# Performance work log

Measured on AMD Instinct MI355X. Metric: run time of the kernel, lower is better.

## Reference

```python
"""Hybrid parallel-head-group backbone block for a diffusion / flow-matching generator.

Inputs:
  x      (BATCH, SEQ, D_MODEL)      noisy latent tokens (flattened GRID_W-wide latent grid)
  c      (BATCH, D_MODEL)           per-sample conditioning vector (timestep + pooled condition)
  ctx    (BATCH, CTX_LEN, D_MODEL)  context tokens (un-noised prefix, no grid / no position)
  c_ctx  (D_MODEL,)                 learned constant conditioning vector for context tokens
  per-layer parameters stacked on a leading DEPTH axis.
Output:
  latent stream (BATCH, SEQ, D_MODEL) after DEPTH layers.

Each layer: adaLN-modulated pre-RMSNorm -> one combined input projection whose columns are
partitioned into four head groups (MLA attention, GQA attention with 2-D axial rotary,
chunked gMLP spatial gating, 2-D Fourier mixing), each branch multiplied by its own SiLU
gate path, concatenated and sent through one output projection, added to the residual with
the adaLN gate. Context tokens run through the same weights (modulated by c_ctx) and read
only context; latent tokens read latent + context keys in one softmax.
"""
import jax, jax.numpy as jnp
from jax import lax

D_MODEL = 1024
BATCH = 16
SEQ = 2048
DEPTH = 2

GRID_W = 64
CTX_LEN = 256
BRANCH_W = D_MODEL // 4
D_MIX = 4 * BRANCH_W

MLA_V_DIM = 64
MLA_HEADS = BRANCH_W // MLA_V_DIM
MLA_NOPE_DIM = 64
MLA_ROPE_DIM = 32
MLA_QK_DIM = MLA_NOPE_DIM + MLA_ROPE_DIM
MLA_Q_RANK = 192
MLA_KV_RANK = 128

GQA_HEAD_DIM = 64
GQA_HEADS = BRANCH_W // GQA_HEAD_DIM
GQA_KV_HEADS = GQA_HEADS // 2

CHUNK = 128
CM_GROUPS = 4
CM_GDIM = BRANCH_W // CM_GROUPS

FNET_GROUPS = 4

Q_BLOCK = 128
ROPE_THETA = 10000.0
EPS = 1e-6

IN_SPLITS = (
    MLA_Q_RANK, MLA_KV_RANK, MLA_ROPE_DIM, BRANCH_W,
    GQA_HEADS * GQA_HEAD_DIM, GQA_KV_HEADS * GQA_HEAD_DIM, GQA_KV_HEADS * GQA_HEAD_DIM, BRANCH_W,
    BRANCH_W, BRANCH_W, BRANCH_W,
    BRANCH_W, BRANCH_W,
)
IN_WIDTH = sum(IN_SPLITS)
SPLIT_IDX = tuple(sum(IN_SPLITS[: i + 1]) for i in range(len(IN_SPLITS) - 1))


def rmsnorm(x, g):
    xf = x.astype(jnp.float32)
    y = xf * lax.rsqrt(jnp.mean(xf * xf, axis=-1, keepdims=True) + EPS)
    return (y * g.astype(jnp.float32)).astype(x.dtype)


def layernorm(x, g, b):
    xf = x.astype(jnp.float32)
    mu = jnp.mean(xf, axis=-1, keepdims=True)
    var = jnp.mean(jnp.square(xf - mu), axis=-1, keepdims=True)
    y = (xf - mu) * lax.rsqrt(var + EPS)
    return (y * g.astype(jnp.float32) + b.astype(jnp.float32)).astype(x.dtype)


def rope_1d(x, pos):
    d = x.shape[-1]
    inv = ROPE_THETA ** (-jnp.arange(0, d, 2, dtype=jnp.float32) / d)
    ang = pos.astype(jnp.float32)[:, None] * inv[None, :]
    cos = jnp.concatenate([jnp.cos(ang), jnp.cos(ang)], -1)[:, None, :]
    sin = jnp.concatenate([jnp.sin(ang), jnp.sin(ang)], -1)[:, None, :]
    xf = x.astype(jnp.float32)
    rot = jnp.concatenate([-xf[..., d // 2:], xf[..., : d // 2]], -1)
    return (xf * cos + rot * sin).astype(x.dtype)


def axial_rope(x, row, col):
    half = x.shape[-1] // 2
    return jnp.concatenate([rope_1d(x[..., :half], row), rope_1d(x[..., half:], col)], -1)


def attend(q, k, v):
    B, S, H, dk = q.shape
    Hk, dv = k.shape[2], v.shape[-1]
    G = H // Hk
    scale = dk ** -0.5
    nb = S // Q_BLOCK
    qb = q.reshape(B, nb, Q_BLOCK, Hk, G, dk).transpose(1, 0, 2, 3, 4, 5)

    def block(qblk):
        s = jnp.einsum("bqkgd,blkd->bkgql", qblk, k).astype(jnp.float32) * scale
        pr = jax.nn.softmax(s, axis=-1).astype(v.dtype)
        return jnp.einsum("bkgql,blkd->bqkgd", pr, v)

    out = lax.map(block, qb)
    return out.transpose(1, 0, 2, 3, 4, 5).reshape(B, S, H * dv)


def attn_features(parts, p, row, col):
    cq, ckv, kr = parts[0], parts[1], parts[2]
    q2, k2, v2 = parts[4], parts[5], parts[6]
    B, S, _ = cq.shape
    q1 = (rmsnorm(cq, p["mla_q_norm"]) @ p["mla_w_uq"]).reshape(B, S, MLA_HEADS, MLA_QK_DIM)
    kv = (rmsnorm(ckv, p["mla_kv_norm"]) @ p["mla_w_ukv"]).reshape(B, S, MLA_HEADS, MLA_NOPE_DIM + MLA_V_DIM)
    k_nope, v1 = kv[..., :MLA_NOPE_DIM], kv[..., MLA_NOPE_DIM:]
    k_rope = jnp.broadcast_to(kr[:, :, None, :], (B, S, MLA_HEADS, MLA_ROPE_DIM))
    k1 = jnp.concatenate([k_nope, k_rope], -1)
    q1 = rmsnorm(q1, p["mla_qn"])
    k1 = rmsnorm(k1, p["mla_kn"])
    q2 = rmsnorm(q2.reshape(B, S, GQA_HEADS, GQA_HEAD_DIM), p["gqa_qn"])
    k2 = rmsnorm(k2.reshape(B, S, GQA_KV_HEADS, GQA_HEAD_DIM), p["gqa_kn"])
    v2 = v2.reshape(B, S, GQA_KV_HEADS, GQA_HEAD_DIM)
    if row is not None:
        q1 = jnp.concatenate([q1[..., :MLA_NOPE_DIM], axial_rope(q1[..., MLA_NOPE_DIM:], row, col)], -1)
        k1 = jnp.concatenate([k1[..., :MLA_NOPE_DIM], axial_rope(k1[..., MLA_NOPE_DIM:], row, col)], -1)
        q2 = axial_rope(q2, row, col)
        k2 = axial_rope(k2, row, col)
    return q1, k1, v1, q2, k2, v2


def chunk_mlp(u, v, p):
    B, S, W = v.shape
    vn = layernorm(v, p["cm_ln_g"], p["cm_ln_b"]).reshape(B, S // CHUNK, CHUNK, CM_GROUPS, CM_GDIM)
    s = jnp.einsum("gpq,bnqgc->bnpgc", p["cm_w_s"], vn) + p["cm_b_s"].T[:, :, None]
    return u * s.reshape(B, S, W)


def fourier(f, w_f):
    B, S, W = f.shape
    ff = f.astype(jnp.float32).reshape(B, S, FNET_GROUPS, W // FNET_GROUPS)
    y = jnp.fft.fft2(ff, axes=(1, 3), norm="ortho").real.astype(f.dtype).reshape(B, S, W)
    return y @ w_f


def merge(parts, att_a, att_b, p):
    ga, gb, u, vc, gc, f, gd = parts[3], parts[7], parts[8], parts[9], parts[10], parts[11], parts[12]
    ya = att_a * jax.nn.silu(ga)
    yb = att_b * jax.nn.silu(gb)
    yc = chunk_mlp(u, vc, p) * jax.nn.silu(gc)
    yd = fourier(f, p["fnet_w"]) * jax.nn.silu(gd)
    return jnp.concatenate([ya, yb, yc, yd], -1) @ p["w_out"]


def layer(x, ctx, c, c_ctx, p, row, col, update_ctx):
    sh, sc, gt = jnp.split(jax.nn.silu(c) @ p["w_mod"] + p["b_mod"], 3, axis=-1)
    shc, scc, gtc = jnp.split(jax.nn.silu(c_ctx) @ p["w_mod"] + p["b_mod"], 3, axis=-1)
    hx = rmsnorm(x, p["norm_g"]) * (1.0 + sc[:, None, :]) + sh[:, None, :]
    hc = rmsnorm(ctx, p["norm_g"]) * (1.0 + scc) + shc
    px = jnp.split(hx @ p["w_in"], SPLIT_IDX, axis=-1)
    pc = jnp.split(hc @ p["w_in"], SPLIT_IDX, axis=-1)
    qa_x, ka_x, va_x, qb_x, kb_x, vb_x = attn_features(px, p, row, col)
    qa_c, ka_c, va_c, qb_c, kb_c, vb_c = attn_features(pc, p, None, None)
    att_a = attend(qa_x, jnp.concatenate([ka_x, ka_c], 1), jnp.concatenate([va_x, va_c], 1))
    att_b = attend(qb_x, jnp.concatenate([kb_x, kb_c], 1), jnp.concatenate([vb_x, vb_c], 1))
    x_new = x + gt[:, None, :] * merge(px, att_a, att_b, p)
    if update_ctx:
        att_ac = attend(qa_c, ka_c, va_c)
        att_bc = attend(qb_c, kb_c, vb_c)
        ctx = ctx + gtc * merge(pc, att_ac, att_bc, p)
    return x_new, ctx


def setup_inputs(seed: int = 0) -> dict:
    key = jax.random.key(seed)
    ks = jax.random.split(key, 24)
    f32 = jnp.float32

    def nrm(k, shape, scale):
        return jax.random.normal(k, shape, f32) * scale

    def gain(k, shape):
        return 1.0 + 0.02 * jax.random.normal(k, shape, f32)

    L, D = DEPTH, D_MODEL
    return {
        "x": nrm(ks[0], (BATCH, SEQ, D), 1.0),
        "c": nrm(ks[1], (BATCH, D), 1.0),
        "ctx": nrm(ks[2], (BATCH, CTX_LEN, D), 1.0),
        "c_ctx": nrm(ks[3], (D,), 1.0),
        "norm_g": gain(ks[4], (L, D)),
        "w_mod": nrm(ks[5], (L, D, 3 * D), 0.5 * D ** -0.5),
        "b_mod": nrm(ks[6], (L, 3 * D), 0.02),
        "w_in": nrm(ks[7], (L, D, IN_WIDTH), D ** -0.5),
        "mla_q_norm": gain(ks[8], (L, MLA_Q_RANK)),
        "mla_w_uq": nrm(ks[9], (L, MLA_Q_RANK, MLA_HEADS * MLA_QK_DIM), MLA_Q_RANK ** -0.5),
        "mla_kv_norm": gain(ks[10], (L, MLA_KV_RANK)),
        "mla_w_ukv": nrm(ks[11], (L, MLA_KV_RANK, MLA_HEADS * (MLA_NOPE_DIM + MLA_V_DIM)), MLA_KV_RANK ** -0.5),
        "mla_qn": gain(ks[12], (L, MLA_QK_DIM)),
        "mla_kn": gain(ks[13], (L, MLA_QK_DIM)),
        "gqa_qn": gain(ks[14], (L, GQA_HEAD_DIM)),
        "gqa_kn": gain(ks[15], (L, GQA_HEAD_DIM)),
        "cm_ln_g": gain(ks[16], (L, BRANCH_W)),
        "cm_ln_b": nrm(ks[17], (L, BRANCH_W), 0.02),
        "cm_w_s": nrm(ks[18], (L, CM_GROUPS, CHUNK, CHUNK), CHUNK ** -0.5),
        "cm_b_s": gain(ks[19], (L, CM_GROUPS, CHUNK)),
        "fnet_w": nrm(ks[20], (L, BRANCH_W, BRANCH_W), BRANCH_W ** -0.5),
        "w_out": nrm(ks[21], (L, D_MIX, D), D_MIX ** -0.5),
    }


def reference(x, c, ctx, c_ctx, norm_g, w_mod, b_mod, w_in, mla_q_norm, mla_w_uq, mla_kv_norm,
              mla_w_ukv, mla_qn, mla_kn, gqa_qn, gqa_kn, cm_ln_g, cm_ln_b, cm_w_s, cm_b_s,
              fnet_w, w_out):
    S = x.shape[1]
    ROWS = S // GRID_W
    row = jnp.repeat(jnp.arange(ROWS, dtype=jnp.int32), GRID_W)
    col = jnp.tile(jnp.arange(GRID_W, dtype=jnp.int32), ROWS)
    for l in range(DEPTH):
        p = dict(norm_g=norm_g[l], w_mod=w_mod[l], b_mod=b_mod[l], w_in=w_in[l],
                 mla_q_norm=mla_q_norm[l], mla_w_uq=mla_w_uq[l], mla_kv_norm=mla_kv_norm[l],
                 mla_w_ukv=mla_w_ukv[l], mla_qn=mla_qn[l], mla_kn=mla_kn[l],
                 gqa_qn=gqa_qn[l], gqa_kn=gqa_kn[l], cm_ln_g=cm_ln_g[l], cm_ln_b=cm_ln_b[l],
                 cm_w_s=cm_w_s[l], cm_b_s=cm_b_s[l], fnet_w=fnet_w[l], w_out=w_out[l])
        x, ctx = layer(x, ctx, c, c_ctx, p, row, col, l < DEPTH - 1)
    return x
```

## Files before the change

### kernel.hip

```cpp
#include <hip/hip_runtime.h>
#include <hip/hip_cooperative_groups.h>
#include <stdint.h>
#include <stdio.h>
namespace cg = cooperative_groups;

#ifndef PER_PHASE_LAUNCH
#define PER_PHASE_LAUNCH 0
#endif

#define DI __device__ __forceinline__
DI int otid() { int t = threadIdx.x; asm volatile("" : "+v"(t)); return t; }
typedef unsigned short bf16_t;
using bf16x8 = __attribute__((ext_vector_type(8))) short;
using f32x16 = __attribute__((ext_vector_type(16))) float;
using f32x4  = __attribute__((ext_vector_type(4))) float;
using f32x2  = __attribute__((ext_vector_type(2))) float;
using u32x4  = __attribute__((ext_vector_type(4))) unsigned;
using u32x2  = __attribute__((ext_vector_type(2))) unsigned;
typedef __bf16 bf16x2_t __attribute__((ext_vector_type(2)));

constexpr int NB = 16, SEQ = 2048, CL = 256, T = 2304, D = 1024, M = NB * T, NIN = 2656, NINP = 2816;
constexpr int O_CQ = 0, O_CKV = 192, O_KR = 320, O_GA = 352, O_Q2 = 608, O_K2 = 864, O_V2 = 992, O_GB = 1120,
              O_U = 1376, O_V = 1632, O_GC = 1888, O_F = 2144, O_GD = 2400;
constexpr int NTHR = 512;
// ... 45 lines not shown
DI unsigned cvtpk(float lo, float hi) { f32x2 v = {lo, hi}; bf16x2_t b = __builtin_convertvector(v, bf16x2_t); return __builtin_bit_cast(unsigned, b); }
DI float bflo(unsigned u) { return __uint_as_float(u << 16); }
DI float bfhi(unsigned u) { return __uint_as_float(u & 0xffff0000u); }
DI bf16_t f2bf(float f) { return (bf16_t)(cvtpk(f, 0.f) & 0xffffu); }
DI float silu(float x) { return x / (1.f + __expf(-x)); }
DI f32x4 unpack4(u32x2 v) { f32x4 r = {bflo(v.x), bfhi(v.x), bflo(v.y), bfhi(v.y)}; return r; }
DI u32x2 pack4(f32x4 v) { u32x2 r = {cvtpk(v[0], v[1]), cvtpk(v[2], v[3])}; return r; }
DI float dpp_f(float v, const int ctrl_sel) {
  const int i = __float_as_int(v); int r;
  if (ctrl_sel == 0) r = __builtin_amdgcn_update_dpp(0, i, 0xB1, 0xF, 0xF, true);
  else if (ctrl_sel == 1) r = __builtin_amdgcn_update_dpp(0, i, 0x4E, 0xF, 0xF, true);
  else if (ctrl_sel == 2) r = __builtin_amdgcn_update_dpp(0, i, 0x124, 0xF, 0xF, true);
  else r = __builtin_amdgcn_update_dpp(0, i, 0x128, 0xF, 0xF, true);
  return __int_as_float(r);
}
DI float red16(float v) { v += dpp_f(v, 0); v += dpp_f(v, 1); v += dpp_f(v, 2); v += dpp_f(v, 3); return v; }
DI float red64(float v) { v = red16(v); v += __shfl_xor(v, 16); v += __shfl_xor(v, 32); return v; }
#define MFMA32(a, b, c) __builtin_amdgcn_mfma_f32_32x32x16_bf16((a), (b), (c), 0, 0, 0)


#define XB_TMO      128
#define XB_XCNT(j)  (256  + 64 * (j))
#define XB_XSUB(j)  (1280 + 64 * (j))
#define XB_XGEN(j)  (2304 + 64 * (j))
#define XB_TOP      3328
#define XB_TOPGEN   3392
#define XCD_BAR_WORDS 3456
#define XB_SPIN_CAP (1u << 22)
#define LAS __attribute__((address_space(3)))
DI unsigned xb_ld(unsigned* p)              { return __hip_atomic_load(p, __ATOMIC_RELAXED, __HIP_MEMORY_SCOPE_AGENT); }
DI unsigned xb_add(unsigned* p, unsigned v) { return __hip_atomic_fetch_add(p, v, __ATOMIC_RELAXED, __HIP_MEMORY_SCOPE_AGENT); }
DI unsigned xb_xcc_id() { return (unsigned)__builtin_amdgcn_s_getreg((3 << 11) | 20) & 0xFu; }
#define XB_SPIN(cond, bar) do { unsigned _sp = 0; while (cond) { __builtin_amdgcn_s_sleep(1); \
    if ((++_sp & 255u) == 0u) { if (xb_ld(&(bar)[XB_TMO])) break; if (_sp > XB_SPIN_CAP) { atomicAdd(&(bar)[XB_TMO], 1u); break; } } } } while (0)
struct XcdBarrier { unsigned* bar; unsigned x; volatile LAS unsigned* st; };
DI XcdBarrier xcd_barrier_post(unsigned* bar, volatile LAS unsigned* st) {
  XcdBarrier b; b.bar = bar; b.x = xb_xcc_id(); b.st = st;
  if (threadIdx.x == 0) (void)xb_add(&bar[XB_XCNT(b.x)], 1u);
  return b;
}
DI void xcd_barrier_complete(unsigned* bar, unsigned x, unsigned& nloc, unsigned& nx) {
  const unsigned G = gridDim.x * gridDim.y * gridDim.z;
  unsigned sum, cnt, mine, sp = 0u;
  for (;;) {
    sum = 0u; cnt = 0u; mine = 0u;
#pragma unroll
    for (unsigned j = 0; j < 16; ++j) { const unsigned c = xb_ld(&bar[XB_XCNT(j)]); sum += c; cnt += (c > 0u) ? 1u : 0u; mine = (j == x) ? c : mine; }
    if (sum == G) break;
    __builtin_amdgcn_s_sleep(1);
    if ((++sp & 255u) == 0u) { if (xb_ld(&bar[XB_TMO])) break; if (sp > XB_SPIN_CAP) { atomicAdd(&bar[XB_TMO], 1u); break; } }
  }
  nloc = mine > 0u ? mine : 1u; nx = cnt > 0u ? cnt : 1u;
}
DI void xcd_barrier(const XcdBarrier& b) {
  asm volatile("s_waitcnt vmcnt(0)" ::: "memory");
  __syncthreads();
  if (threadIdx.x == 0) {
    unsigned* bar = b.bar;
    __builtin_amdgcn_s_waitcnt(0);
    unsigned nloc = b.st[0], nx = b.st[1];
    if (nloc == 0u) { xcd_barrier_complete(bar, b.x, nloc, nx); b.st[0] = nloc; b.st[1] = nx; }
    const unsigned old = xb_add(&bar[XB_XSUB(b.x)], 1u);
    const unsigned gen = old / nloc;
    if (old + 1u == (gen + 1u) * nloc) {
      __builtin_amdgcn_fence(__ATOMIC_RELEASE, "agent");
      asm volatile("s_waitcnt vmcnt(0)" ::: "memory");
      const unsigned og = xb_add(&bar[XB_TOP], 1u);
      const unsigned tg = og / nx;
      if (og + 1u == (tg + 1u) * nx) xb_add(&bar[XB_TOPGEN], 1u);
      else XB_SPIN(xb_ld(&bar[XB_TOPGEN]) == tg, bar);
      __builtin_amdgcn_fence(__ATOMIC_ACQUIRE, "agent");
      xb_add(&bar[XB_XGEN(b.x)], 1u);
      asm volatile("s_waitcnt vmcnt(0)" ::: "memory");
    } else {
      XB_SPIN(xb_ld(&bar[XB_XGEN(b.x)]) == gen, bar);
      __builtin_amdgcn_fence(__ATOMIC_ACQUIRE, "agent");
      asm volatile("s_waitcnt vmcnt(0)" ::: "memory");
    }
  }
  __syncthreads();
}

template <class Epi>
DI void gemm_tile(const bf16_t* __restrict__ A, int lda, const bf16_t* __restrict__ Bt, int ldb, int K, char* lds, Epi epi) {
  const int tid_full = otid(); const int tid = tid_full & 255; lds += (tid_full >> 8) * HALF_LDS;
  const int lane = tid & 63, w = tid >> 6, l31 = lane & 31, h = lane >> 5;
  const int wr = w >> 1, wc = w & 1;
  const int lrow = tid >> 3, lch = (tid & 7) ^ ((tid >> 4) & 7);
  const bf16_t* ag = A + (size_t)lrow * lda + lch * 8;
  const bf16_t* bg = Bt + (size_t)lrow * ldb + lch * 8;
  const size_t a32 = (size_t)32 * lda, b32 = (size_t)32 * ldb;
  f32x16 acc[2][2];
#pragma unroll
  for (int i = 0; i < 2; ++i)
#pragma unroll
    for (int j = 0; j < 2; ++j)
#pragma unroll
      for (int e = 0; e < 16; ++e) acc[i][j][e] = 0.f;
  const int nk = K >> 6;
  const int rsw = (l31 >> 1) & 7;
  const int aoff = (wr * 64 + l31) * 128, boff = 16384 + (wc * 64 + l31) * 128;
  char* ldst = lds + tid * 16;
#define G_DMA(BUF, KT) { const int ko_ = (KT) * 64; char* nb_ = ldst + (BUF) * 32768; _Pragma("unroll") for (int i = 0; i < 4; ++i) { \
    __builtin_amdgcn_global_load_lds((const unsigned*)(ag + i * a32 + ko_), (__attribute__((address_space(3))) unsigned*)(nb_ + i * 4096), 16, 0, 0); \
    __builtin_amdgcn_global_load_lds((const unsigned*)(bg + i * b32 + ko_), (__attribute__((address_space(3))) unsigned*)(nb_ + 16384 + i * 4096), 16, 0, 0); } }
#define G_COMPUTE(BUF) { const char* cur = lds + (BUF) * 32768; bf16x8 af[2][2], bf[2][2]; \
    { const int off = ((0 + h) ^ rsw) << 4; _Pragma("unroll") for (int i = 0; i < 2; ++i) { af[0][i] = *(const bf16x8*)(cur + aoff + i * 4096 + off); bf[0][i] = *(const bf16x8*)(cur + boff + i * 4096 + off); } } \
    _Pragma("unroll") for (int ks = 0; ks < 4; ++ks) { \
      if (ks < 3) { const int off = ((2 * (ks + 1) + h) ^ rsw) << 4; _Pragma("unroll") for (int i = 0; i < 2; ++i) { af[(ks + 1) & 1][i] = *(const bf16x8*)(cur + aoff + i * 4096 + off); bf[(ks + 1) & 1][i] = *(const bf16x8*)(cur + boff + i * 4096 + off); } } \
      _Pragma("unroll") for (int i = 0; i < 2; ++i) _Pragma("unroll") for (int j = 0; j < 2; ++j) acc[i][j] = MFMA32(bf[ks & 1][j], af[ks & 1][i], acc[i][j]); } }
#define G_WAIT() { asm volatile("s_waitcnt vmcnt(0)" ::: "memory"); __syncthreads(); }
  G_DMA(0, 0);
  G_WAIT();
  for (int kt = 0; kt < nk; kt += 2) {
    if (kt + 1 < nk) G_DMA(1, kt + 1);
    G_COMPUTE(0);
    G_WAIT();
    if (kt + 1 < nk) {
      if (kt + 2 < nk) G_DMA(0, kt + 2);
      G_COMPUTE(1);
      G_WAIT();
    }
  }
#undef G_DMA
#undef G_COMPUTE
#undef G_WAIT
  float* ct = (float*)lds;
#pragma unroll
  for (int i = 0; i < 2; ++i)
#pragma unroll
    for (int j = 0; j < 2; ++j)
#pragma unroll
      for (int q = 0; q < 4; ++q) {
        f32x4 v = {acc[i][j][4 * q], acc[i][j][4 * q + 1], acc[i][j][4 * q + 2], acc[i][j][4 * q + 3]};
        *(f32x4*)(ct + (wr * 64 + i * 32 + l31) * 132 + wc * 64 + j * 32 + 8 * q + 4 * h) = v;
      }
  __syncthreads();
#pragma unroll 4
  for (int it = 0; it < 16; ++it) {
    const int idx = it * 256 + tid; const int row = idx >> 5, c4 = (idx & 31) * 4;
    f32x4 v = *(const f32x4*)(ct + row * 132 + c4);
    epi(row, c4, v);
  }
  __syncthreads();
}


DI int g8_lds_byte(int r, int c) { int st = (r >> 4) * 2 + (c >> 5), rr = r & 15, cc = c & 31, ob = rr * 64 + cc * 2; return st * 1024 + (ob ^ (((ob >> 9) & 1) << 5)); }
DI void g8_stage_rc(int b, int& R, int& C) { int st = b / 1024, sb = b % 1024, swz = sb ^ (((sb >> 9) & 1) << 5); R = (st >> 1) * 16 + swz / 64; C = (st & 1) * 32 + (swz % 64) / 2; }
template <class Epi>
DI void gemm256(const bf16_t* __restrict__ A, int lda, const bf16_t* __restrict__ Bt, int ldb, int K, char* lds, Epi epi) {
  constexpr int BK = 64, HALFR = 128, HTB = HALFR * BK * 2;
  const int tid = otid();
  const int wid = tid >> 6, lane = tid & 63, wr = wid >> 2, wc = wid & 3, fr = lane & 15, fq = lane >> 4;
  const int obs = (fr * 64 + fq * 16) ^ ((((fr * 64 + fq * 16) >> 9) & 1) << 5);
  const char* lrda = lds + wr * 8192 + obs; const char* lrdb = lds + 4 * HTB + wc * 4096 + obs;
  int sr0, sc0, sr1, sc1; g8_stage_rc(tid * 16, sr0, sc0); g8_stage_rc(tid * 16 + 8192, sr1, sc1);
  const unsigned oa0 = (unsigned)(sr0 * lda + sc0) * 2u, oa1 = (unsigned)(sr1 * lda + sc1) * 2u;
#define ob0 oa0
#define ob1 oa1
#define SA8(b, h) (lds + ((b) * 2 + (h)) * HTB)
#define SB8(b, h) (lds + (4 + (b) * 2 + (h)) * HTB)
#define STAGE_A(Pp, br, kt) { const char* g_ = (const char*)(A + (size_t)(br) * lda + (size_t)(kt) * BK); \
    __builtin_amdgcn_global_load_lds((const unsigned*)(g_ + oa0), (LAS unsigned*)((Pp) + tid * 16), 16, 0, 0); \
    __builtin_amdgcn_global_load_lds((const unsigned*)(g_ + oa1), (LAS unsigned*)((Pp) + tid * 16 + 8192), 16, 0, 0); }
#define STAGE_B(Pp, br, kt) { const char* g_ = (const char*)(Bt + (size_t)(br) * ldb + (size_t)(kt) * BK); \
    __builtin_amdgcn_global_load_lds((const unsigned*)(g_ + ob0), (LAS unsigned*)((Pp) + tid * 16), 16, 0, 0); \
    __builtin_amdgcn_global_load_lds((const unsigned*)(g_ + ob1), (LAS unsigned*)((Pp) + tid * 16 + 8192), 16, 0, 0); }
#define LDA8(dst, b, h) _Pragma("unroll") for (int m = 0; m < 4; ++m) _Pragma("unroll") for (int k = 0; k < 2; ++k) \
    dst[m][k] = *(const bf16x8*)(lrda + ((b) * 2 + (h)) * HTB + (2 * m + k) * 1024)
#define LDB8(dst, b, h) _Pragma("unroll") for (int n = 0; n < 2; ++n) _Pragma("unroll") for (int k = 0; k < 2; ++k) \
    dst[n][k] = *(const bf16x8*)(lrdb + ((b) * 2 + (h)) * HTB + (2 * n + k) * 1024)
#define MMA8(ai, bj, AT, BT) { __builtin_amdgcn_s_setprio(1); \
    _Pragma("unroll") for (int m = 0; m < 4; ++m) _Pragma("unroll") for (int n = 0; n < 2; ++n) _Pragma("unroll") for (int k = 0; k < 2; ++k) \
      acc[ai][bj][m][n] = __builtin_amdgcn_mfma_f32_16x16x32_bf16(AT[m][k], BT[n][k], acc[ai][bj][m][n], 0, 0, 0); \
    __builtin_amdgcn_s_setprio(0); }
#define WAIT_V(n) asm volatile("s_waitcnt vmcnt(" #n ")" ::: "memory")
#define WAIT_L(n) asm volatile("s_waitcnt lgkmcnt(" #n ")" ::: "memory")
#define BAR8 __builtin_amdgcn_s_barrier()
#define SCHED8 __builtin_amdgcn_sched_barrier(0)
  f32x4 acc[2][2][4][2];
#pragma unroll
  for (int a = 0; a < 2; ++a)
#pragma unroll
    for (int b = 0; b < 2; ++b)
#pragma unroll
      for (int m = 0; m < 4; ++m)
#pragma unroll
// ... 469 lines not shown
      __syncthreads();
      for (int e = tq; e < 17 * 512; e += 256) {
        const int i = e >> 9, k = (e & 511) + 512 * half;
        const float cv = (i < 16) ? p->c[i * 1024 + k] : p->c_ctx[k];
        sl[e] = silu(cv);
      }
      __syncthreads();
      const float* wp = p->w_mod + ((size_t)l * 1024 + 512 * half + kg * 64) * 3072 + n;
#pragma unroll 4
      for (int kk = 0; kk < 64; ++kk) {
        const float wv = wp[(size_t)kk * 3072];
#pragma unroll
        for (int i = 0; i < 17; ++i) acc[i] = fmaf(sl[i * 512 + kg * 64 + kk], wv, acc[i]);
      }
    }
    __syncthreads();
#pragma unroll
    for (int i = 0; i < 17; ++i) sl[(kg * 17 + i) * 32 + cn] = acc[i];
    __syncthreads();
    for (int e = tq; e < 17 * 32; e += 256) {
      const int i = e >> 5, c2 = e & 31;
      float s = 0.f;
#pragma unroll
      for (int g = 0; g < 8; ++g) s += sl[(g * 17 + i) * 32 + c2];
      const int nn = (it % 96) * 32 + c2;
      mod[((size_t)l * 17 + i) * 3072 + nn] = s + p->b_mod[l * 3072 + nn];
    }
    __syncthreads();
  }
}

DI void phase_norm(KP p, int l) {
  unsigned char* ws = p->ws; asm volatile("" : "+s"(ws));
  const float* xl = (l == 0) ? p->x : p->out;
  const float* xc = (l == 0) ? p->ctx : (const float*)(ws + WS_CTX1);
  const float* g = p->norm_g + l * 1024;
  const float* mod = (const float*)(ws + WS_MOD) + (size_t)l * 17 * 3072;
  bf16_t* hx = (bf16_t*)(ws + WS_R1);
  const int tid = otid(); const int lane = tid & 63;
  const int gw = blockIdx.x * (NTHR / 64) + (tid >> 6), nw = gridDim.x * (NTHR / 64);
  const int rpw = (M + nw - 1) / nw;
  int cur_mod = -1;
  f32x4 G[4], SH[4];
#pragma unroll 2
  for (int r = gw * rpw; r < min(M, (gw + 1) * rpw); ++r) {
    const int b = r / T, t = r % T;
    const float* src = (t < SEQ) ? xl + ((size_t)b * SEQ + t) * 1024 : xc + ((size_t)b * CL + (t - SEQ)) * 1024;
    const int mrow = (t < SEQ) ? b : 16;
    if (mrow != cur_mod) {
      cur_mod = mrow;
      const float* mr = mod + (size_t)mrow * 3072;
#pragma unroll
      for (int i = 0; i < 4; ++i) {
        const int k = i * 256 + lane * 4;
        const f32x4 gg = *(const f32x4*)(g + k), sc = *(const f32x4*)(mr + 1024 + k);
        SH[i] = *(const f32x4*)(mr + k);
#pragma unroll
        for (int e = 0; e < 4; ++e) G[i][e] = gg[e] * (1.f + sc[e]);
      }
    }
    f32x4 v[4]; float ss = 0.f;
#pragma unroll
    for (int i = 0; i < 4; ++i) { v[i] = *(const f32x4*)(src + i * 256 + lane * 4); ss += v[i][0] * v[i][0] + v[i][1] * v[i][1] + v[i][2] * v[i][2] + v[i][3] * v[i][3]; }
    ss = red64(ss);
    const float rstd = rsqrtf(ss * (1.f / 1024.f) + 1e-6f);
#pragma unroll
    for (int i = 0; i < 4; ++i) {
      const int k = i * 256 + lane * 4;
      f32x4 o;
#pragma unroll
      for (int e = 0; e < 4; ++e) o[e] = v[i][e] * rstd * G[i][e] + SH[i][e];
      *(u32x2*)(hx + (size_t)r * 1024 + k) = pack4(o);
    }
  }
}

DI void phase_inproj(KP p, int l, char* lds) {
  unsigned char* ws = p->ws; asm volatile("" : "+s"(ws));
  const bf16_t* hx = (const bf16_t*)(ws + WS_R1);
  const bf16_t* wt = (const bf16_t*)(ws + WS_WIN) + (size_t)l * NINP * 1024;
  bf16_t* P = (bf16_t*)(ws + WS_P);
  const int xcd = blockIdx.x & 7, lb = blockIdx.x >> 3, nlb = gridDim.x >> 3, hb = __builtin_amdgcn_readfirstlane(otid() >> 8);
  constexpr int NBIG = 18 * 10;
  for (int j = lb; j < NBIG + 18; j += nlb) {
    if (j < NBIG) {
      int mloc, ntile;
      if (j < 144) { mloc = (j % 72) >> 2; ntile = (j / 72) * 4 + (j & 3); } else { const int j2 = j - 144; mloc = j2 >> 1; ntile = 8 + (j2 & 1); }
      const int mt = 18 * xcd + mloc;
      if (l == 1 && (mt % 9) == 8 && !(ntile == 0 || ntile == 1 || ntile == 3 || ntile == 4)) continue;
      const int m0 = mt * 256, n0 = ntile * 256;
      gemm256(hx + (size_t)m0 * 1024, 1024, wt + (size_t)n0 * 1024, 1024, 1024, lds, [&](int m, int n, f32x4 v) {
        __builtin_nontemporal_store(pack4(v), (u32x2*)(P + (size_t)(m0 + m) * NIN + n0 + n));
      });
    } else {
      const int mt = 36 * xcd + 2 * (j - NBIG) + hb;
      if (l == 1 && (mt % 18) >= 16) continue;
      const int m0 = mt * 128;
      gemm_tile(hx + (size_t)m0 * 1024, 1024, wt + (size_t)2560 * 1024, 1024, 1024, lds, [&](int m, int n, f32x4 v) {
        if (2560 + n < NIN) __builtin_nontemporal_store(pack4(v), (u32x2*)(P + (size_t)(m0 + m) * NIN + 2560 + n));
      });
    }
  }
}

DI void rope4(f32x4& v, int u, const float sg, const float* cs) {
#pragma unroll
  for (int e = 0; e < 4; ++e) {
    const float xp = __shfl_xor(v[e], 4);
    v[e] = v[e] * cs[2 * e] + sg * xp * cs[2 * e + 1];
  }
}
DI void rope2(float& a, float& b, const float sg, const f32x4 cs) {
  const float ap = __shfl_xor(a, 4), bp = __shfl_xor(b, 4);
  a = a * cs[0] + sg * ap * cs[1];
  b = b * cs[2] + sg * bp * cs[3];
}

DI void phase_feat_a(KP p, int l, char* lds) {
  unsigned char* ws = p->ws; asm volatile("" : "+s"(ws));
  const bf16_t* P = (const bf16_t*)(ws + WS_P);
  bf16_t* cqn = (bf16_t*)(ws + WS_R1 + R1_CQN);
  bf16_t* ckvn = (bf16_t*)(ws + WS_R1 + R1_CKVN);
  bf16_t* QB = (bf16_t*)(ws + WS_QB); bf16_t* KB = (bf16_t*)(ws + WS_KB); bf16_t* VBT = (bf16_t*)(ws + WS_VBT);
  bf16_t* vnT = (bf16_t*)(ws + WS_VNT);
  const float* rg = (const float*)(ws + WS_ROPG);
  const int tid = otid(); const int lane = tid & 63, u = lane & 15, sub = lane >> 4;
  const int gw = blockIdx.x * (NTHR / 64) + (tid >> 6), nw = gridDim.x * (NTHR / 64);
  const int hb = tid >> 8, tq = tid & 255; char* ldh = lds + hb * HALF_LDS;
  {
    constexpr int STR = 144;
    const float* lg = p->cm_ln_g + l * 256; const float* lbp = p->cm_ln_b + l * 256;
    for (int unit = 2 * blockIdx.x + hb; unit < (M / 64) * 2; unit += 2 * gridDim.x) {
      const int grp = unit >> 1; const bool isv2 = unit & 1;
      const int r0 = grp * 64; const int b = r0 / T, t0 = r0 % T;
      if (!isv2) {
        const int c = tq & 31, rb = 2 * (tq >> 5);
        f32x4 g0 = *(const f32x4*)(lg + 8 * c), g1 = *(const f32x4*)(lg + 8 * c + 4), b0 = *(const f32x4*)(lbp + 8 * c), b1 = *(const f32x4*)(lbp + 8 * c + 4);
        const float gg[8] = {g0[0], g0[1], g0[2], g0[3], g1[0], g1[1], g1[2], g1[3]};
        const float bb[8] = {b0[0], b0[1], b0[2], b0[3], b1[0], b1[1], b1[2], b1[3]};
#pragma unroll
        for (int i = 0; i < 4; ++i) {
          float vn[2][8];
#pragma unroll
          for (int rr = 0; rr < 2; ++rr) {
            const int row = rb + 16 * i + rr;
            u32x4 q = *(const u32x4*)(P + (size_t)(r0 + row) * NIN + O_V + 8 * c);
            float f[8] = {bflo(q.x), bfhi(q.x), bflo(q.y), bfhi(q.y), bflo(q.z), bfhi(q.z), bflo(q.w), bfhi(q.w)};
            float s1 = 0.f, s2 = 0.f;
#pragma unroll
            for (int e = 0; e < 8; ++e) { s1 += f[e]; s2 += f[e] * f[e]; }
#pragma unroll
            for (int m = 1; m < 32; m <<= 1) { s1 += __shfl_xor(s1, m); s2 += __shfl_xor(s2, m); }
            const float mu = s1 * (1.f / 256.f); const float var = fmaxf(s2 * (1.f / 256.f) - mu * mu, 0.f); const float rs = rsqrtf(var + 1e-6f);
#pragma unroll
            for (int e = 0; e < 8; ++e) vn[rr][e] = (f[e] - mu) * rs * gg[e] + bb[e];
          }
#pragma unroll
          for (int e = 0; e < 8; ++e) *(unsigned*)(ldh + (8 * c + e) * STR + (rb + 16 * i) * 2) = cvtpk(vn[0][e], vn[1][e]);
        }
        __syncthreads();
        bf16_t* vo = vnT + (size_t)(r0 >> 7) * 256 * 128 + (r0 & 127);
#pragma unroll
        for (int i = 0; i < 8; ++i) {
          const int ch = (tq >> 3) + 32 * i, part = tq & 7;
          *(u32x4*)(vo + (size_t)ch * 128 + part * 8) = *(const u32x4*)(ldh + ch * STR + part * 16);
        }
      } else {
        const int c = tq & 15, rb = 2 * (tq >> 4);
#pragma unroll
        for (int i = 0; i < 2; ++i) {
          u32x4 q0 = *(const u32x4*)(P + (size_t)(r0 + rb + 32 * i) * NIN + O_V2 + 8 * c);
          u32x4 q1 = *(const u32x4*)(P + (size_t)(r0 + rb + 32 * i + 1) * NIN + O_V2 + 8 * c);
          const unsigned a[4] = {q0.x, q0.y, q0.z, q0.w}, d[4] = {q1.x, q1.y, q1.z, q1.w};
#pragma unroll
          for (int e = 0; e < 4; ++e) {
            *(unsigned*)(ldh + (8 * c + 2 * e) * STR + (rb + 32 * i) * 2) = (a[e] & 0xffffu) | (d[e] << 16);
            *(unsigned*)(ldh + (8 * c + 2 * e + 1) * STR + (rb + 32 * i) * 2) = (a[e] >> 16) | (d[e] & 0xffff0000u);
          }
// ... 112 lines not shown
  const bf16_t* q1r = (const bf16_t*)(ws + WS_R1 + R1_Q1R);
  const bf16_t* krw = (const bf16_t*)(ws + WS_R1 + R1_KR);
  bf16_t* QA = (bf16_t*)(ws + WS_QA); bf16_t* KA = (bf16_t*)(ws + WS_KA);
  const float* rm = (const float*)(ws + WS_ROPM);
  const int tid = otid(); const int lane = tid & 63, u = lane & 15, sub = lane >> 4;
  const int gw = blockIdx.x * (NTHR / 64) + (tid >> 6), nw = gridDim.x * (NTHR / 64);
  {
    const bf16_t* FT = (const bf16_t*)(ws + WS_FT); bf16_t* FTF = (bf16_t*)(ws + WS_FTF);
    for (int task = gw; task < NB * 256 * 4; task += nw) {
      const int row = task >> 2, k8 = (task & 3) * 512 + lane * 8;
      const bf16_t* fr = FT + (size_t)row * 4096;
      const bool cosp = k8 < 1024;
      const int f0 = cosp ? k8 : 2048 + (k8 - 1024);
      const int mi = cosp ? 2048 - k8 : 4096 - (k8 - 1024);
      const u32x4 fw = *(const u32x4*)(fr + f0), ml = *(const u32x4*)(fr + mi - 8);
      const float m0v = bflo((unsigned)fr[(mi < 4096) ? mi : 4095]);
      const float f[8] = {bflo(fw.x), bfhi(fw.x), bflo(fw.y), bfhi(fw.y), bflo(fw.z), bfhi(fw.z), bflo(fw.w), bfhi(fw.w)};
      const float mr[8] = {m0v, bfhi(ml.w), bflo(ml.w), bfhi(ml.z), bflo(ml.z), bfhi(ml.y), bflo(ml.y), bfhi(ml.x)};
      float v[8];
#pragma unroll
      for (int e = 0; e < 8; ++e) {
        const int k = k8 + e;
        if (k < 1024) v[e] = f[e] + ((k == 0) ? 0.f : mr[e]);
        else if (k == 1024) v[e] = bflo((unsigned)fr[1024]);
        else v[e] = f[e] - mr[e];
      }
      u32x4 o = {cvtpk(v[0], v[1]), cvtpk(v[2], v[3]), cvtpk(v[4], v[5]), cvtpk(v[6], v[7])};
      *(u32x4*)(FTF + (size_t)row * 2048 + k8) = o;
    }
  }
#pragma unroll 4
  for (int task = gw; task < M / 4; task += nw) {
    const int r = task * 4 + sub; const int b = r / T, t = r % T;
    const unsigned krp = *(const unsigned*)(P + (size_t)r * NIN + O_KR + 2 * u);
    const int posm = (u & 8) ? (t & 63) : (t >> 6); const float sgm = (u & 4) ? 1.f : -1.f;
    const f32x4 csm = *(const f32x4*)(rm + (posm * 8 + 2 * (u & 3)) * 2);
    const f32x4 gq4 = *(const f32x4*)(p->mla_qn + l * 96 + 4 * u), gk4 = *(const f32x4*)(p->mla_kn + l * 96 + 4 * u);
    const f32x2 gq2 = *(const f32x2*)(p->mla_qn + l * 96 + 64 + 2 * u), gk2 = *(const f32x2*)(p->mla_kn + l * 96 + 64 + 2 * u);
#pragma unroll
    for (int hh = 0; hh < 8; ++hh) {
      const bool isq = hh < 4; const int hd = hh & 3;
      f32x4 v; float ra, rb;
      if (isq) {
        v = unpack4(*(const u32x2*)(q1r + (size_t)r * 384 + 96 * hd + 4 * u));
        const unsigned rr = *(const unsigned*)(q1r + (size_t)r * 384 + 96 * hd + 64 + 2 * u); ra = bflo(rr); rb = bfhi(rr);
      } else {
        v = unpack4(*(const u32x2*)(krw + (size_t)r * 256 + 64 * hd + 4 * u));
        ra = bflo(krp); rb = bfhi(krp);
      }
      float ss = red16(v[0] * v[0] + v[1] * v[1] + v[2] * v[2] + v[3] * v[3] + ra * ra + rb * rb);
      const float rs = rsqrtf(ss * (1.f / 96.f) + 1e-6f);
      const f32x4 g = isq ? gq4 : gk4; const f32x2 g2 = isq ? gq2 : gk2;
#pragma unroll
      for (int e = 0; e < 4; ++e) v[e] = v[e] * rs * g[e];
      ra = ra * rs * g2[0]; rb = rb * rs * g2[1];
      if (t < SEQ) rope2(ra, rb, sgm, csm);
      if (isq) {
        const float cq = 1.4426950408889634f / __builtin_sqrtf(96.f);
#pragma unroll
        for (int e = 0; e < 4; ++e) v[e] *= cq;
        ra *= cq; rb *= cq;
      }
      bf16_t* dst = (isq ? QA : KA) + (((size_t)b * 4 + hd) * T + t) * 96;
      *(u32x2*)(dst + 4 * u) = pack4(v);
      *(unsigned*)(dst + 64 + 2 * u) = cvtpk(ra, rb);
    }
  }
}

DI void phase_mix(KP p, int l, char* lds) {
  unsigned char* ws = p->ws; asm volatile("" : "+s"(ws));
  const bf16_t* P = (const bf16_t*)(ws + WS_P);
  bf16_t* Y = (bf16_t*)(ws + WS_R1);
  bf16_t* YD = (bf16_t*)(ws + WS_YD);
  const bf16_t* QA = (const bf16_t*)(ws + WS_QA); const bf16_t* KA = (const bf16_t*)(ws + WS_KA); const bf16_t* VAT = (const bf16_t*)(ws + WS_VAT);
  const bf16_t* QB = (const bf16_t*)(ws + WS_QB); const bf16_t* KB = (const bf16_t*)(ws + WS_KB); const bf16_t* VBT = (const bf16_t*)(ws + WS_VBT);
  const bf16_t* FTF = (const bf16_t*)(ws + WS_FTF); const bf16_t* FTC = (const bf16_t*)(ws + WS_FTC);
  const bf16_t* DL = (const bf16_t*)(ws + WS_DLAT); const bf16_t* DC = (const bf16_t*)(ws + WS_DCTX);
  const bf16_t* vnT = (const bf16_t*)(ws + WS_VNT);
  const bf16_t* wsb = (const bf16_t*)(ws + WS_WS) + (size_t)l * 4 * 128 * 128;
  const bool upd = (l == 0);
  const float sbA = ((const float*)(ws + WS_SBND))[l * 2], sbB = ((const float*)(ws + WS_SBND))[l * 2 + 1];
  const int xcd = blockIdx.x & 7, lb = 2 * (blockIdx.x >> 3) + __builtin_amdgcn_readfirstlane(otid() >> 8), nlb = 2 * (gridDim.x >> 3);
  const int nDL = 64, nA = 0, nB = 0, nDC = upd ? 8 : 0, nAc = 0, nBc = 0, nCM = 144, nFN = upd ? 72 : 64;
  const int e0 = nDL, e1 = e0 + nA, e2 = e1 + nB, e3 = e2 + nDC, e4 = e3 + nAc, e5 = e4 + nBc, e6 = e5 + nCM, e7 = e6 + nFN;
  unsigned* cnt = (unsigned*)(ws + WS_CNT) + l * 288;
  const bf16_t* wf = (const bf16_t*)(ws + WS_WF) + (size_t)l * 256 * 256;
  {
    const int lbw = blockIdx.x >> 3, nlbw = gridDim.x >> 3;
    const int nW = upd ? 144 : 128;
    for (int it = lbw; it < nW; it += nlbw) {
      const bool isA = (it < 64) || (it >= 128 && it < 136);
      int b, hd, q0, k0, nk;
      if (it < 128) { const int i2 = it & 63; b = 2 * xcd + (i2 >> 5); hd = (i2 >> 3) & 3; q0 = (i2 & 7) * 256; k0 = 0; nk = T; }
      else { const int i2 = (it - 128) & 7; b = 2 * xcd + (i2 >> 2); hd = i2 & 3; q0 = SEQ; k0 = SEQ; nk = CL; }
      const size_t r0 = (size_t)b * T + q0; const size_t bh = (size_t)b * 4 + hd, bk = (size_t)b * 2 + (hd >> 1);
      if (isA) {
        if (sbA <= 30.f) attn_item8<96, true>(QA + (bh * T + q0) * 96, KA + (bh * T + k0) * 96, VAT + bh * 64 * T + k0, nk, lds, P + r0 * NIN + O_GA + 64 * hd, Y + r0 * 1024 + 64 * hd, sbA);
        else attn_item8<96, false>(QA + (bh * T + q0) * 96, KA + (bh * T + k0) * 96, VAT + bh * 64 * T + k0, nk, lds, P + r0 * NIN + O_GA + 64 * hd, Y + r0 * 1024 + 64 * hd, 0.f);
      } else {
        if (sbB <= 30.f) attn_item8<64, true>(QB + (bh * T + q0) * 64, KB + (bk * T + k0) * 64, VBT + bk * 64 * T + k0, nk, lds, P + r0 * NIN + O_GB + 64 * hd, Y + r0 * 1024 + 256 + 64 * hd, sbB);
        else attn_item8<64, false>(QB + (bh * T + q0) * 64, KB + (bk * T + k0) * 64, VBT + bk * 64 * T + k0, nk, lds, P + r0 * NIN + O_GB + 64 * hd, Y + r0 * 1024 + 256 + 64 * hd, 0.f);
      }
    }
    __syncthreads();
  }
  const int tid0 = otid() & 255;
  for (int it = lb; it < e7; it += nlb) {
    if (it >= e6) {
      const int i2 = it - e6; const int mpb = upd ? 18 : 16; const int mloc = i2 >> 1, nt = i2 & 1;
      const int mt = (2 * xcd + mloc / mpb) * 18 + (mloc % mpb);
      if (tid0 == 0) {
        unsigned sp = 0;
        while (__hip_atomic_load(&cnt[mt], __ATOMIC_RELAXED, __HIP_MEMORY_SCOPE_AGENT) < 2u) { __builtin_amdgcn_s_sleep(2); if (++sp > (1u << 24)) break; }
        __builtin_amdgcn_fence(__ATOMIC_ACQUIRE, "agent");
        asm volatile("s_waitcnt vmcnt(0)" ::: "memory");
      }
      __syncthreads();
      const int m0 = mt * 128, n0 = nt * 128;
      gemm_tile(YD + (size_t)m0 * 256, 256, wf + (size_t)n0 * 256, 256, 256, lds, [&](int m, int n, f32x4 v) {
        const size_t r = (size_t)m0 + m;
        f32x4 gd = unpack4(*(const u32x2*)(P + r * NIN + O_GD + n0 + n));
        f32x4 o = {v[0] * silu(gd[0]), v[1] * silu(gd[1]), v[2] * silu(gd[2]), v[3] * silu(gd[3])};
        *(u32x2*)(Y + r * 1024 + 768 + n0 + n) = pack4(o); });
      continue;
    }
    if (it < e0 || (it >= e2 && it < e3)) {
      const bool isl = it < e0; const int i2 = isl ? it : it - e2;
      int b, mt, nt, K; const bf16_t* Ap; const bf16_t* Bp; float sc; size_t rbase;
      if (isl) { b = 2 * xcd + (i2 >> 5); mt = (i2 >> 1) & 15; nt = i2 & 1; K = 2048; Ap = DL + (size_t)mt * 128 * 2048; Bp = FTF + ((size_t)b * 256 + nt * 128) * 2048; sc = 0.00276213586f; rbase = (size_t)b * T + mt * 128; }
      else { b = 2 * xcd + (i2 >> 2); mt = (i2 >> 1) & 1; nt = i2 & 1; K = 512; Ap = DC + (size_t)mt * 128 * 512; Bp = FTC + ((size_t)b * 256 + nt * 128) * 512; sc = 0.0078125f; rbase = (size_t)b * T + SEQ + mt * 128; }
      bf16_t* yo = YD + rbase * 256 + nt * 128;
      gemm_tile(Ap, K, Bp, K, K, lds, [&](int m, int n, f32x4 v) {
        f32x4 o = {v[0] * sc, v[1] * sc, v[2] * sc, v[3] * sc};
        *(u32x2*)(yo + (size_t)m * 256 + n) = pack4(o); });
      asm volatile("s_waitcnt vmcnt(0)" ::: "memory");
      __syncthreads();
      if (tid0 == 0) {
        __builtin_amdgcn_fence(__ATOMIC_RELEASE, "agent");
        asm volatile("s_waitcnt vmcnt(0)" ::: "memory");
        __hip_atomic_fetch_add(&cnt[b * 18 + (isl ? mt : 16 + mt)], 1u, __ATOMIC_RELAXED, __HIP_MEMORY_SCOPE_AGENT);
      }
    } else {
      const int i2 = it - e5; const int bl = i2 / 72, rem = i2 % 72; const int chl = rem >> 2, g = rem & 3;
      const int ch = (2 * xcd + bl) * 18 + chl;
      if (!upd && chl >= 16) continue;
      const float* bs = p->cm_b_s + ((size_t)l * 4 + g) * 128;
      const bf16_t* Pr = P + (size_t)ch * 128 * NIN + 64 * g; bf16_t* Yr = Y + (size_t)ch * 128 * 1024 + 512 + 64 * g;
      gemm_tile(wsb + (size_t)g * 128 * 128, 128, vnT + ((size_t)ch * 256 + 64 * g) * 128, 128, 128, lds, [&](int m, int n, f32x4 v) {
        if (n < 64) {
          const float bias = bs[m];
          f32x4 uu = unpack4(*(const u32x2*)(Pr + (size_t)m * NIN + O_U + n)), gc = unpack4(*(const u32x2*)(Pr + (size_t)m * NIN + O_GC + n));
          f32x4 o;
#pragma unroll
          for (int e = 0; e < 4; ++e) o[e] = uu[e] * (v[e] + bias) * silu(gc[e]);
          *(u32x2*)(Yr + (size_t)m * 1024 + n) = pack4(o);
        } });
    }
  }
}

DI void phase_outproj(KP p, int l, char* lds) {
  unsigned char* ws = p->ws; asm volatile("" : "+s"(ws));
  const bf16_t* Y = (const bf16_t*)(ws + WS_R1);
  const bf16_t* wo = (const bf16_t*)(ws + WS_WOUT) + (size_t)l * 1024 * 1024;
  const float* mod = (const float*)(ws + WS_MOD) + (size_t)l * 17 * 3072;
  const float* xl = (l == 0) ? p->x : p->out;
  float* ctx1 = (float*)(ws + WS_CTX1);
  const int xcd = blockIdx.x & 7, lb = blockIdx.x >> 3, nlb = gridDim.x >> 3, hb = __builtin_amdgcn_readfirstlane(otid() >> 8);
  const int nsm = (l == 0) ? 16 : 0;
  for (int j = lb; j < 64; j += nlb) {
    {
      const int mi = j >> 2, nt = j & 3;
      const int bb = 2 * xcd + (mi >> 3), tt = mi & 7;
      const int m0 = (bb * 9 + tt) * 256, n0 = nt * 256;
      const float* src = xl + ((size_t)bb * SEQ + tt * 256) * 1024;
      float* dst = p->out + ((size_t)bb * SEQ + tt * 256) * 1024;
      const float* gt = mod + (size_t)bb * 3072 + 2048;
      gemm256(Y + (size_t)m0 * 1024, 1024, wo + (size_t)n0 * 1024, 1024, 1024, lds, [&](int m, int n, f32x4 v) {
        const size_t o = (size_t)m * 1024 + n0 + n;
        f32x4 xv = __builtin_nontemporal_load((const f32x4*)(src + o)), g = *(const f32x4*)(gt + n0 + n);
        f32x4 r = {xv[0] + g[0] * v[0], xv[1] + g[1] * v[1], xv[2] + g[2] * v[2], xv[3] + g[3] * v[3]};
        __builtin_nontemporal_store(r, (f32x4*)(dst + o)); });
    }
  }
  for (int j = lb; j < nsm; j += nlb) {
    {
      const int item = 2 * j + hb; const int bb = 2 * xcd + (item >> 4), m128 = (item >> 3) & 1, nt = item & 7;
      const int m0 = (bb * 18 + 16 + m128) * 128, n0 = nt * 128;
      const float* src = p->ctx + ((size_t)bb * CL + m128 * 128) * 1024;
      float* dst = ctx1 + ((size_t)bb * CL + m128 * 128) * 1024;
      const float* gt = mod + (size_t)16 * 3072 + 2048;
      gemm_tile(Y + (size_t)m0 * 1024, 1024, wo + (size_t)n0 * 1024, 1024, 1024, lds, [&](int m, int n, f32x4 v) {
        const size_t o = (size_t)m * 1024 + n0 + n;
        f32x4 xv = *(const f32x4*)(src + o), g = *(const f32x4*)(gt + n0 + n);
        f32x4 r = {xv[0] + g[0] * v[0], xv[1] + g[1] * v[1], xv[2] + g[2] * v[2], xv[3] + g[3] * v[3]};
        *(f32x4*)(dst + o) = r; });
    }
  }
}

__global__ void __launch_bounds__(NTHR, 2) fwd_megakernel(Params p_byval) {
  KP p = (KP)__builtin_amdgcn_kernarg_segment_ptr();
  extern __shared__ __attribute__((aligned(16))) char lds[];
  cg::grid_group grid = cg::this_grid();
  uint4* xbw = (uint4*)(lds + LDS_MAIN);
  if (threadIdx.x == 0) *xbw = make_uint4(0u, 0u, 0u, 0u);
  __syncthreads();
  XcdBarrier xb = xcd_barrier_post((unsigned*)(p->ws + WS_BAR), (volatile LAS unsigned*)xbw);
  if (p->ph_hi < p->ph_lo) grid.sync();
  (void)p_byval;
  for (int ph = p->ph_lo; ph < p->ph_hi; ++ph) {
    asm volatile("" : "+s"(p));
    if (ph == 0) phase0(p, lds);
    else {
      const int l = (ph - 1) / 7, s = (ph - 1) % 7;
      switch (s) {
        case 0: phase_norm(p, l); break;
        case 1: phase_inproj(p, l, lds); break;
        case 2: phase_feat_a(p, l, lds); break;
        case 3: phase_feat_b(p, l, lds); break;
        case 4: phase_feat_c(p, l); break;
        case 5: phase_mix(p, l, lds); break;
        default: phase_outproj(p, l, lds); break;
      }
    }
    if (ph + 1 < p->ph_hi) xcd_barrier(xb);
  }
}

extern "C" void kernel_launch(void* const* d_in, const int* in_sizes, int n_in, void* d_out, int out_size, void* d_ws, size_t ws_size, hipStream_t stream) {
  static int grid_blocks = 0;
  if (!grid_blocks) {
    int dev = 0, cus = 0, per_cu = 0;
    hipGetDevice(&dev);
    hipDeviceGetAttribute(&cus, hipDeviceAttributeMultiprocessorCount, dev);
    hipFuncSetAttribute((const void*)fwd_megakernel, hipFuncAttributeMaxDynamicSharedMemorySize, LDS_BYTES);
    hipOccupancyMaxActiveBlocksPerMultiprocessor(&per_cu, fwd_megakernel, NTHR, LDS_BYTES);
    if (per_cu > 1) per_cu = 1;
    if (per_cu < 1) per_cu = 1;
// ... 22 lines not shown
```

Before: 1.885 ms.

## Pack two chunks per gMLP spatial GEMM tile and rebalance in-projection tail work

The chunked gMLP spatial-gating GEMM used to compute a 128-wide N tile but keep only the first 64 columns, wasting half the MFMA work. It now fills the second half of the B tile with a second chunk, using a new B-pointer jump for the upper rows, so each tile produces two useful 64-column outputs and the item count halves. Separately, the in-projection's 18 leftover narrow tiles are now given to the blocks that have fewer big tiles, instead of being appended round-robin after them. This relies on the index arithmetic for the jumped B rows and remapped outputs being correct.

```diff
diff --git a/kernel.hip b/kernel.hip
--- a/kernel.hip
+++ b/kernel.hip
@@ -151,7 +151,7 @@
 }
 
 template <class Epi>
-DI void gemm_tile(const bf16_t* __restrict__ A, int lda, const bf16_t* __restrict__ Bt, int ldb, int K, char* lds, Epi epi) {
+DI void gemm_tile(const bf16_t* __restrict__ A, int lda, const bf16_t* __restrict__ Bt, int ldb, int K, char* lds, Epi epi, const size_t bjump = 0) {
   const int tid_full = otid(); const int tid = tid_full & 255; lds += (tid_full >> 8) * HALF_LDS;
   const int lane = tid & 63, w = tid >> 6, l31 = lane & 31, h = lane >> 5;
   const int wr = w >> 1, wc = w & 1;
@@ -172,7 +172,7 @@
   char* ldst = lds + tid * 16;
 #define G_DMA(BUF, KT) { const int ko_ = (KT) * 64; char* nb_ = ldst + (BUF) * 32768; _Pragma("unroll") for (int i = 0; i < 4; ++i) { \
     __builtin_amdgcn_global_load_lds((const unsigned*)(ag + i * a32 + ko_), (__attribute__((address_space(3))) unsigned*)(nb_ + i * 4096), 16, 0, 0); \
-    __builtin_amdgcn_global_load_lds((const unsigned*)(bg + i * b32 + ko_), (__attribute__((address_space(3))) unsigned*)(nb_ + 16384 + i * 4096), 16, 0, 0); } }
+    __builtin_amdgcn_global_load_lds((const unsigned*)(bg + i * b32 + (i >= 2 ? bjump : (size_t)0) + ko_), (__attribute__((address_space(3))) unsigned*)(nb_ + 16384 + i * 4096), 16, 0, 0); } }
 #define G_COMPUTE(BUF) { const char* cur = lds + (BUF) * 32768; bf16x8 af[2][2], bf[2][2]; \
     { const int off = ((0 + h) ^ rsw) << 4; _Pragma("unroll") for (int i = 0; i < 2; ++i) { af[0][i] = *(const bf16x8*)(cur + aoff + i * 4096 + off); bf[0][i] = *(const bf16x8*)(cur + boff + i * 4096 + off); } } \
     _Pragma("unroll") for (int ks = 0; ks < 4; ++ks) { \
@@ -808,8 +808,8 @@
   bf16_t* P = (bf16_t*)(ws + WS_P);
   const int xcd = blockIdx.x & 7, lb = blockIdx.x >> 3, nlb = gridDim.x >> 3, hb = __builtin_amdgcn_readfirstlane(otid() >> 8);
   constexpr int NBIG = 18 * 10;
-  for (int j = lb; j < NBIG + 18; j += nlb) {
-    if (j < NBIG) {
+  for (int j = lb; j < NBIG; j += nlb) {
+    {
       int mloc, ntile;
       if (j < 144) { mloc = (j % 72) >> 2; ntile = (j / 72) * 4 + (j & 3); } else { const int j2 = j - 144; mloc = j2 >> 1; ntile = 8 + (j2 & 1); }
       const int mt = 18 * xcd + mloc;
@@ -818,8 +818,12 @@
       gemm256(hx + (size_t)m0 * 1024, 1024, wt + (size_t)n0 * 1024, 1024, 1024, lds, [&](int m, int n, f32x4 v) {
         __builtin_nontemporal_store(pack4(v), (u32x2*)(P + (size_t)(m0 + m) * NIN + n0 + n));
       });
-    } else {
-      const int mt = 36 * xcd + 2 * (j - NBIG) + hb;
+    }
+  }
+  const int nfull = NBIG % nlb, nfree = (nfull == 0) ? nlb : nlb - nfull;
+  for (int sp = (nfull == 0) ? lb : lb - nfull; sp >= 0 && sp < 18; sp += nfree) {
+    {
+      const int mt = 36 * xcd + 2 * sp + hb;
       if (l == 1 && (mt % 18) >= 16) continue;
       const int m0 = mt * 128;
       gemm_tile(hx + (size_t)m0 * 1024, 1024, wt + (size_t)2560 * 1024, 1024, 1024, lds, [&](int m, int n, f32x4 v) {
@@ -1098,7 +1102,7 @@
   const bool upd = (l == 0);
   const float sbA = ((const float*)(ws + WS_SBND))[l * 2], sbB = ((const float*)(ws + WS_SBND))[l * 2 + 1];
   const int xcd = blockIdx.x & 7, lb = 2 * (blockIdx.x >> 3) + __builtin_amdgcn_readfirstlane(otid() >> 8), nlb = 2 * (gridDim.x >> 3);
-  const int nDL = 64, nA = 0, nB = 0, nDC = upd ? 8 : 0, nAc = 0, nBc = 0, nCM = 144, nFN = upd ? 72 : 64;
+  const int nDL = 64, nA = 0, nB = 0, nDC = upd ? 8 : 0, nAc = 0, nBc = 0, nCM = 72, nFN = upd ? 72 : 64;
   const int e0 = nDL, e1 = e0 + nA, e2 = e1 + nB, e3 = e2 + nDC, e4 = e3 + nAc, e5 = e4 + nBc, e6 = e5 + nCM, e7 = e6 + nFN;
   unsigned* cnt = (unsigned*)(ws + WS_CNT) + l * 288;
   const bf16_t* wf = (const bf16_t*)(ws + WS_WF) + (size_t)l * 256 * 256;
@@ -1158,20 +1162,21 @@
         __hip_atomic_fetch_add(&cnt[b * 18 + (isl ? mt : 16 + mt)], 1u, __ATOMIC_RELAXED, __HIP_MEMORY_SCOPE_AGENT);
       }
     } else {
-      const int i2 = it - e5; const int bl = i2 / 72, rem = i2 % 72; const int chl = rem >> 2, g = rem & 3;
-      const int ch = (2 * xcd + bl) * 18 + chl;
-      if (!upd && chl >= 16) continue;
+      const int i2 = it - e5; const int bl = i2 / 36, rem = i2 % 36; const int cpl = rem >> 2, g = rem & 3;
+      const int ch = (2 * xcd + bl) * 18 + 2 * cpl;
+      if (!upd && cpl >= 8) continue;
       const float* bs = p->cm_b_s + ((size_t)l * 4 + g) * 128;
       const bf16_t* Pr = P + (size_t)ch * 128 * NIN + 64 * g; bf16_t* Yr = Y + (size_t)ch * 128 * 1024 + 512 + 64 * g;
       gemm_tile(wsb + (size_t)g * 128 * 128, 128, vnT + ((size_t)ch * 256 + 64 * g) * 128, 128, 128, lds, [&](int m, int n, f32x4 v) {
-        if (n < 64) {
-          const float bias = bs[m];
-          f32x4 uu = unpack4(*(const u32x2*)(Pr + (size_t)m * NIN + O_U + n)), gc = unpack4(*(const u32x2*)(Pr + (size_t)m * NIN + O_GC + n));
-          f32x4 o;
-#pragma unroll
-          for (int e = 0; e < 4; ++e) o[e] = uu[e] * (v[e] + bias) * silu(gc[e]);
-          *(u32x2*)(Yr + (size_t)m * 1024 + n) = pack4(o);
-        } });
+        const int c2 = n >> 6, nn = n & 63;
+        const size_t rr = (size_t)c2 * 128 + m;
+        const float bias = bs[m];
+        f32x4 uu = unpack4(*(const u32x2*)(Pr + rr * NIN + O_U + nn)), gc = unpack4(*(const u32x2*)(Pr + rr * NIN + O_GC + nn));
+        f32x4 o;
+#pragma unroll
+        for (int e = 0; e < 4; ++e) o[e] = uu[e] * (v[e] + bias) * silu(gc[e]);
+        *(u32x2*)(Yr + rr * 1024 + nn) = pack4(o);
+      }, (size_t)192 * 128);
     }
   }
 }
```

Result: no change. 1.872 ms (median of 2 runs) (-0.7%).
